# Optimization experiments

Hardware: AMD Instinct MI355X
Metric: run time of the kernel (lower is better)

Reference implementation:

```python
import jax, jax.numpy as jnp
from jax import lax
import numpy as np

D_MODEL = 2048
BATCH = 2
SEQ = 4096
DEPTH = 1

CTX_LEN = 256
GRID_W = 64
D_MIX = D_MODEL
D_LRU = D_MIX // 2
LRU_BLOCKS = 8
LRU_BS = D_LRU // LRU_BLOCKS
CONV_W = 4
LRU_C = 8.0
D_MV = D_MIX - D_LRU
M_HEADS = 8
M_DV = D_MV // M_HEADS
M_DK = M_DV // 2
D_MQK = M_HEADS * M_DK
CHUNK = 128
D_FF = ((8 * D_MODEL // 3 + 255) // 256) * 256
N_MOD = 9
EPS = 1e-6
HALF = 0.5
IN_WIDTHS = (D_LRU, D_LRU, D_MQK, D_MQK, D_MV, D_MV, 4 * M_HEADS)
D_IN = sum(IN_WIDTHS)
SPLITS = [int(s) for s in np.cumsum(IN_WIDTHS)[:-1]]


def rmsnorm(x, g):
    xf = x.astype(jnp.float32)
    y = xf * lax.rsqrt(jnp.mean(xf * xf, axis=-1, keepdims=True) + EPS)
    return (y * g.astype(jnp.float32)).astype(x.dtype)


def modulate(h, shift, scale):
    return h * (1 + scale) + shift


def swiglu(h, w_up, w_down):
    gate, up = jnp.split(h @ w_up, 2, axis=-1)
    return (jax.nn.silu(gate) * up) @ w_down


def centred_conv(x, w, b):
    T = x.shape[1]
    lo = CONV_W // 2
    xp = jnp.pad(x, ((0, 0), (lo, CONV_W - 1 - lo), (0, 0)))
    return b + sum(xp[:, k:k + T] * w[k] for k in range(CONV_W))


def linear_scan(a, bx, h0):
    bx = bx.at[:, 0].add(a[:, 0] * h0)

    def combine(l, r):
        al, bl = l
        ar, br = r
        return al * ar, ar * bl + br

    _, h = lax.associative_scan(combine, (a, bx), axis=1)
    return h


def rglru_dir(xc, w_r, b_r, w_i, b_i, lam, h0):
    B, T, _ = xc.shape
    xb = xc.reshape(B, T, LRU_BLOCKS, LRU_BS)
    r = jax.nn.sigmoid(jnp.einsum('btnc,ncd->btnd', xb, w_r).reshape(B, T, D_LRU) + b_r)
    i = jax.nn.sigmoid(jnp.einsum('btnc,ncd->btnd', xb, w_i).reshape(B, T, D_LRU) + b_i)
    log_a = -LRU_C * r * jax.nn.softplus(-lam.astype(jnp.float32))
    a = jnp.exp(log_a)
    mult = jnp.sqrt(-jnp.expm1(2.0 * log_a))
    return linear_scan(a, mult * i * xc, h0)


def rglru_bidir(u_lat, u_ctx, conv_w, conv_b, w_r, b_r, w_i, b_i, lam):
    f32 = jnp.float32
    xl = centred_conv(u_lat.astype(f32), conv_w, conv_b)
    xc = centred_conv(u_ctx.astype(f32), conv_w, conv_b)
    z = jnp.zeros((xc.shape[0], D_LRU), f32)

    def run(d, seq, h0):
        return rglru_dir(seq, w_r[d], b_r[d], w_i[d], b_i[d], lam[d], h0)

    hc_f = run(0, xc, z)
    hl_f = run(0, xl, hc_f[:, -1])
    hc_b = run(1, xc[:, ::-1], z)
    hl_b = run(1, xl[:, ::-1], hc_b[:, -1])
    return hl_f + hl_b[:, ::-1], hc_f + hc_b[:, ::-1]


def mlstm_dir(q, k, v, ig, fg, state0):
    B, H, T, DK = q.shape
    DV = v.shape[-1]
    nc = T // CHUNK

    def chunks(t):
        t = t.reshape((B, H, nc, CHUNK) + t.shape[3:])
        return jnp.moveaxis(t, 2, 0)

    log_f = jax.nn.log_sigmoid(fg)
    lower = jnp.tril(jnp.ones((CHUNK, CHUNK), dtype=bool))

    def step(state, xs):
        C, n, m = state
        qc, kc, vc, ic, lfc = xs
        bcum = jnp.cumsum(lfc, axis=-1)
        dmat = bcum[..., :, None] - bcum[..., None, :] + ic[..., None, :]
        dmat = jnp.where(lower, dmat, -jnp.inf)
        inter = bcum + m[..., None]
        m_row = jnp.maximum(inter, jnp.max(dmat, axis=-1))
        w = jnp.einsum('bhtk,bhsk->bhts', qc, kc) * jnp.exp(dmat - m_row[..., None])
        s_inter = jnp.exp(inter - m_row)
        num = s_inter[..., None] * jnp.einsum('bhvk,bhtk->bhtv', C, qc) + jnp.einsum('bhts,bhsv->bhtv', w, vc)
        den = s_inter * jnp.einsum('bhk,bhtk->bht', n, qc) + jnp.sum(w, axis=-1)
        h = num / jnp.maximum(jnp.abs(den), jnp.exp(-m_row))[..., None]
        b_last = bcum[..., -1]
        g = b_last[..., None] - bcum + ic
        m_new = jnp.maximum(b_last + m, jnp.max(g, axis=-1))
        decay = jnp.exp(b_last + m - m_new)
        wg = jnp.exp(g - m_new[..., None])
        C_new = decay[..., None, None] * C + jnp.einsum('bhs,bhsv,bhsk->bhvk', wg, vc, kc)
        n_new = decay[..., None] * n + jnp.einsum('bhs,bhsk->bhk', wg, kc)
        return (C_new, n_new, m_new), h

    state, hs = lax.scan(step, state0, (chunks(q), chunks(k), chunks(v), chunks(ig), chunks(log_f)))
    h = jnp.moveaxis(hs, 0, 2).reshape(B, H, T, DV)
    return h, state


def mlstm_prep(q, k, v, gt):
    f32 = jnp.float32
    B, T, _ = q.shape

    def heads(t, d):
        return t.astype(f32).reshape(B, T, M_HEADS, d).transpose(0, 2, 1, 3)

    gates = gt.astype(f32).reshape(B, T, 4, M_HEADS).transpose(2, 0, 3, 1)
    return heads(q, M_DK), heads(k, M_DK) * (M_DK ** -0.5), heads(v, M_DV), gates


def mlstm_bidir(lat, ctx_in):
    ql, kl, vl, gl = lat
    qc, kc, vc, gc = ctx_in
    B = qc.shape[0]
    f32 = jnp.float32
    zero = (jnp.zeros((B, M_HEADS, M_DV, M_DK), f32), jnp.zeros((B, M_HEADS, M_DK), f32),
            jnp.zeros((B, M_HEADS), f32))

    def fl(t):
        return jnp.flip(t, axis=2)

    hc_f, st_f = mlstm_dir(qc, kc, vc, gc[0], gc[1], zero)
    hl_f, _ = mlstm_dir(ql, kl, vl, gl[0], gl[1], st_f)
    hc_b, st_b = mlstm_dir(fl(qc), fl(kc), fl(vc), jnp.flip(gc[2], -1), jnp.flip(gc[3], -1), zero)
    hl_b, _ = mlstm_dir(fl(ql), fl(kl), fl(vl), jnp.flip(gl[2], -1), jnp.flip(gl[3], -1), st_b)
    return hl_f + fl(hl_b), hc_f + fl(hc_b)


def mlstm_headnorm(hh, gain):
    B, H, T, DV = hh.shape
    hh = hh * lax.rsqrt(jnp.mean(hh * hh, axis=-1, keepdims=True) + EPS)
    return hh.transpose(0, 2, 1, 3).reshape(B, T, H * DV) * gain.astype(jnp.float32)


def to_colmajor(t, rows):
    B, T, F = t.shape
    return t.reshape(B, rows, GRID_W, F).transpose(0, 2, 1, 3).reshape(B, T, F)


def from_colmajor(t, rows):
    B, T, F = t.shape
    return t.reshape(B, GRID_W, rows, F).transpose(0, 2, 1, 3).reshape(B, T, F)


def token_mix(h, hc, rows, is_last, w_in, b_mgate, lru_conv_w, lru_conv_b, lru_w_r, lru_b_r,
              lru_w_i, lru_b_i, lru_lam, mlstm_norm, w_out):
    lx, lg, q, k, v, o, gt = jnp.split(h @ w_in, SPLITS, axis=-1)
    lxc, lgc, qc, kc, vc, oc, gtc = jnp.split(hc @ w_in, SPLITS, axis=-1)
    f32 = jnp.float32
    rl, rc = rglru_bidir(lx, lxc, lru_conv_w, lru_conv_b, lru_w_r, lru_b_r, lru_w_i, lru_b_i, lru_lam)
    lru_lat = jax.nn.gelu(lg.astype(f32)) * rl
    cm = lambda t: to_colmajor(t, rows)
    ml, mc = mlstm_bidir(mlstm_prep(cm(q), cm(k), cm(v), cm(gt) + b_mgate),
                         mlstm_prep(qc, kc, vc, gtc + b_mgate))
    mls_lat = from_colmajor(mlstm_headnorm(ml, mlstm_norm), rows) * jax.nn.sigmoid(o.astype(f32))
    y = jnp.concatenate([lru_lat, mls_lat], axis=-1).astype(h.dtype) @ w_out
    if is_last:
        return y, None
    lru_c = jax.nn.gelu(lgc.astype(f32)) * rc
    mls_c = mlstm_headnorm(mc, mlstm_norm) * jax.nn.sigmoid(oc.astype(f32))
    yc = jnp.concatenate([lru_c, mls_c], axis=-1).astype(hc.dtype) @ w_out
    return y, yc


def layer(x, ctx, mod, mod_c, rows, is_last, ffn1_norm, ffn1_w_up, ffn1_w_down, mix_norm, w_in,
          b_mgate, lru_conv_w, lru_conv_b, lru_w_r, lru_b_r, lru_w_i, lru_b_i, lru_lam, mlstm_norm,
          w_out, ffn2_norm, ffn2_w_up, ffn2_w_down):
    sh1, sc1, g1, sh2, sc2, g2, sh3, sc3, g3 = jnp.split(mod, N_MOD, axis=-1)
    csh1, csc1, cg1, csh2, csc2, cg2, csh3, csc3, cg3 = jnp.split(mod_c, N_MOD, axis=-1)
    x = x + HALF * g1 * swiglu(modulate(rmsnorm(x, ffn1_norm), sh1, sc1), ffn1_w_up, ffn1_w_down)
    ctx = ctx + HALF * cg1 * swiglu(modulate(rmsnorm(ctx, ffn1_norm), csh1, csc1), ffn1_w_up, ffn1_w_down)
    h = modulate(rmsnorm(x, mix_norm), sh2, sc2)
    hc = modulate(rmsnorm(ctx, mix_norm), csh2, csc2)
    y, yc = token_mix(h, hc, rows, is_last, w_in, b_mgate, lru_conv_w, lru_conv_b, lru_w_r, lru_b_r,
                      lru_w_i, lru_b_i, lru_lam, mlstm_norm, w_out)
    x = x + g2 * y
    x = x + HALF * g3 * swiglu(modulate(rmsnorm(x, ffn2_norm), sh3, sc3), ffn2_w_up, ffn2_w_down)
    if not is_last:
        ctx = ctx + cg2 * yc
        ctx = ctx + HALF * cg3 * swiglu(modulate(rmsnorm(ctx, ffn2_norm), csh3, csc3), ffn2_w_up, ffn2_w_down)
    return x, ctx


def setup_inputs(seed: int = 0) -> dict:
    key = jax.random.key(seed)
    ks = jax.random.split(key, 32)
    f32 = jnp.float32

    def nrm(k, shape, s):
        return jax.random.normal(k, shape, f32) * s

    x = nrm(ks[0], (BATCH, SEQ, D_MODEL), 1.0)
    c = nrm(ks[1], (BATCH, D_MODEL), 1.0)
    ctx = nrm(ks[2], (BATCH, CTX_LEN, D_MODEL), 1.0)
    c_ctx = nrm(ks[3], (D_MODEL,), 1.0)
    ada_w = nrm(ks[4], (DEPTH, D_MODEL, N_MOD * D_MODEL), 0.5 * D_MODEL ** -0.5)
    ada_b = nrm(ks[5], (DEPTH, N_MOD * D_MODEL), 0.01)
    ffn1_norm = 1.0 + nrm(ks[6], (DEPTH, D_MODEL), 0.01)
    ffn1_w_up = nrm(ks[7], (DEPTH, D_MODEL, 2 * D_FF), D_MODEL ** -0.5)
    ffn1_w_down = nrm(ks[8], (DEPTH, D_FF, D_MODEL), D_FF ** -0.5)
    mix_norm = 1.0 + nrm(ks[9], (DEPTH, D_MODEL), 0.01)
    w_in = nrm(ks[10], (DEPTH, D_MODEL, D_IN), D_MODEL ** -0.5)
    f_off = jnp.stack([jnp.zeros((M_HEADS,), f32), jnp.linspace(3.0, 6.0, M_HEADS, dtype=f32)])
    b_mgate = (nrm(ks[11], (DEPTH, 2, 2, M_HEADS), 0.1) + f_off).reshape(DEPTH, 4 * M_HEADS)
    lru_conv_w = nrm(ks[12], (DEPTH, CONV_W, D_LRU), CONV_W ** -0.5)
    lru_conv_b = nrm(ks[13], (DEPTH, D_LRU), 0.01)
    lru_w_r = nrm(ks[14], (DEPTH, 2, LRU_BLOCKS, LRU_BS, LRU_BS), LRU_BS ** -0.5)
    lru_b_r = nrm(ks[15], (DEPTH, 2, D_LRU), 0.01)
    lru_w_i = nrm(ks[16], (DEPTH, 2, LRU_BLOCKS, LRU_BS, LRU_BS), LRU_BS ** -0.5)
    lru_b_i = nrm(ks[17], (DEPTH, 2, D_LRU), 0.01)
    a0 = jax.random.uniform(ks[18], (DEPTH, 2, D_LRU), f32, minval=0.9, maxval=0.999)
    lru_lam = jnp.log(a0) - jnp.log1p(-a0)
    mlstm_norm = 1.0 + nrm(ks[19], (DEPTH, D_MV), 0.01)
    w_out = nrm(ks[20], (DEPTH, D_MIX, D_MODEL), D_MIX ** -0.5)
    ffn2_norm = 1.0 + nrm(ks[21], (DEPTH, D_MODEL), 0.01)
    ffn2_w_up = nrm(ks[22], (DEPTH, D_MODEL, 2 * D_FF), D_MODEL ** -0.5)
# ... rest of the reference not shown
```

## Files before the change

kernel.hip:

```cpp
#include <hip/hip_runtime.h>
#include <hip/hip_cooperative_groups.h>
#include <cstdio>
#include <cstdint>
namespace cg = cooperative_groups;
#define STAGE 99
namespace pg8 {
#define PG8_LAS __attribute__((address_space(3)))
typedef unsigned short bf16_t;
typedef short bf16x8 __attribute__((ext_vector_type(8)));
typedef float f32x4 __attribute__((ext_vector_type(4)));
typedef unsigned u32x4 __attribute__((ext_vector_type(4)));
constexpr int BM = 256, BK = 64, HALF = 128, HTB = HALF * BK * 2  , STAGE_BYTES = 8 * HTB, NXCD = 8, WGM = 8;

__host__ __device__ __forceinline__ int lds_byte(int r, int c) { const int st = (r >> 4) * 2 + (c >> 5), rr = r & 15, cc = c & 31, ob = rr * 64 + cc * 2; return st * 1024 + (ob ^ (((ob >> 9) & 1) << 5)); }
__host__ __device__ __forceinline__ void stage_rc(int b, int& R, int& C) { const int st = b / 1024, sb = b % 1024, swz = sb ^ (((sb >> 9) & 1) << 5); R = (st >> 1) * 16 + swz / 64; C = (st & 1) * 32 + (swz % 64) / 2; }
__host__ __device__ __forceinline__ int perm32(int rho) { const int n = rho >> 4, i = rho & 15; return 8 * (i >> 2) + 4 * n + (i & 3); }

struct Unit { int pm, pn; };
struct Gemm { const bf16_t* A; const bf16_t* Bt; int M, N, K; };

struct StaticOrder {
    int nM, nN, nwg, G, c;
    __host__ __device__ void init(int M, int N, int G_, int c_) { nM = M / BM; nN = N / BM; nwg = nM * nN; G = G_; c = c_; }
    __host__ __device__ bool next(int i, Unit& u) const {
        const long L = (long)i * G + c; if (L >= nwg) return false;
        int wgid = (int)L; { const int q = nwg / NXCD, r = nwg % NXCD, xcd = wgid % NXCD, off = wgid / NXCD; wgid = (xcd < r ? xcd * (q + 1) : r * (q + 1) + (xcd - r) * q) + off; }
        const int nig = WGM * nN, gid = wgid / nig, fm = gid * WGM, gsz = (nM - fm) < WGM ? (nM - fm) : WGM;
        u.pm = fm + ((wgid % nig) % gsz); u.pn = (wgid % nig) / gsz; return true;
    }
    __device__ __forceinline__ void a_ready(const Unit&) const {}
    __device__ __forceinline__ void done(const Unit&) const {}
};

__device__ __forceinline__ unsigned cvt_pk_bf16(float lo, float hi) { unsigned r; asm volatile("v_cvt_pk_bf16_f32 %0, %1, %2" : "=v"(r) : "v"(lo), "v"(hi)); return r; }
typedef float f32x2 __attribute__((ext_vector_type(2)));
__device__ __forceinline__ f32x2 gelu_pk(f32x2 v) {
    const f32x2 av = __builtin_elementwise_abs(v), d = av * 0.2316418882f + 1.0f;
    f32x2 t; t.x = __builtin_amdgcn_rcpf(d.x); t.y = __builtin_amdgcn_rcpf(d.y);
    f32x2 q = t * 0.5307027145f + (-0.7265760135f); q = q * t + 0.7107068705f; q = q * t + (-0.142248368f); q = q * t + 0.127414796f; q = q * t;
    const f32x2 s = (v * v) * (-0.72134752044f);
    f32x2 e; e.x = __builtin_amdgcn_exp2f(s.x); e.y = __builtin_amdgcn_exp2f(s.y);
    const f32x2 m = v * (q * e), r = v - m;
    f32x2 o; o.x = v.x < 0.f ? m.x : r.x; o.y = v.y < 0.f ? m.y : r.y; return o;
}

template <class Epi, class Sched, bool ALIGN_EPI = false, bool SP2 = false>
__device__ __forceinline__ void gemm_phase(PG8_LAS unsigned char* lds, const Gemm g, const Sched& S, const Epi& E) {
    const int tid = threadIdx.x, wid = __builtin_amdgcn_readfirstlane(tid >> 6), lane = tid & 63, wr = wid >> 2, wc = wid & 3, fr = lane & 15, fq = lane >> 4;
    const int K = g.K, nt = K / BK;
    unsigned voffA[2], voffB[2];
#pragma unroll
    for (int i = 0; i < 2; ++i) { int R, C; stage_rc(tid * 16 + i * 8192, R, C); const int Rb = Epi::PERM ? ((R & ~31) + perm32(R & 31)) : R;
        voffA[i] = (unsigned)(R * K + C) * 2u; voffB[i] = (unsigned)(Rb * K + C) * 2u; }
    const size_t kstep = (size_t)(BK * 2);
    const size_t hstep = (size_t)HALF * K * 2;
    const size_t tstep = 2 * hstep;
    const unsigned ldsw = (unsigned)wid * 1024u;
    const int aoff = lds_byte(wr * 64 + fr, fq * 8), boff = lds_byte(wc * 32 + fr, fq * 8);
#define PG8_SA(b, h) (((b) * 2 + (h)) * HTB)
#define PG8_SB(b, h) ((4 + (b) * 2 + (h)) * HTB)
#define PG8_STAGE(bufoff, gbase, voff) do { _Pragma("unroll") for (int _i = 0; _i < 2; ++_i) \
        __builtin_amdgcn_global_load_lds((const unsigned*)((const char*)(gbase) + (voff)[_i]), (PG8_LAS unsigned*)(lds + (bufoff) + ldsw + _i * 8192), 16, 0, 0); } while (0)
#define PG8_LDA(dst, b, h) do { _Pragma("unroll") for (int m = 0; m < 4; ++m) _Pragma("unroll") for (int k = 0; k < 2; ++k) dst[m][k] = *(const PG8_LAS bf16x8*)(lds + PG8_SA(b, h) + aoff + m * 2048 + k * 1024); } while (0)
#define PG8_LDB(dst, b, h) do { _Pragma("unroll") for (int n = 0; n < 2; ++n) _Pragma("unroll") for (int k = 0; k < 2; ++k) dst[n][k] = *(const PG8_LAS bf16x8*)(lds + PG8_SB(b, h) + boff + n * 2048 + k * 1024); } while (0)
#define PG8_MMA(ai, bj, At, Bt) do { __builtin_amdgcn_s_setprio(1); _Pragma("unroll") for (int m = 0; m < 4; ++m) _Pragma("unroll") for (int n = 0; n < 2; ++n) _Pragma("unroll") for (int k = 0; k < 2; ++k) \
        acc[ai][bj][m][n] = __builtin_amdgcn_mfma_f32_16x16x32_bf16(Bt[n][k], At[m][k], acc[ai][bj][m][n], 0, 0, 0); __builtin_amdgcn_s_setprio(0); } while (0)
#define PG8_WAIT_V(n) asm volatile("s_waitcnt vmcnt(" #n ")" ::: "memory")
#define PG8_WAIT_L(n) asm volatile("s_waitcnt lgkmcnt(" #n ")" ::: "memory")
#define PG8_BAR __builtin_amdgcn_s_barrier()
#define PG8_SCHED __builtin_amdgcn_sched_barrier(0)
    Unit cur, nxt; int ui = 0;
    if (!S.next(0, cur)) return;
    f32x4 acc[2][2][4][2];
#pragma unroll
    for (int a = 0; a < 2; ++a)
#pragma unroll
        for (int b = 0; b < 2; ++b)
#pragma unroll
            for (int m = 0; m < 4; ++m)
#pragma unroll
                for (int n = 0; n < 2; ++n) acc[a][b][m][n] = (f32x4){0.f, 0.f, 0.f, 0.f};
    bf16x8 At[4][2], B0[2][2], B1[2][2];
    const char* cA = (const char*)g.A + (size_t)cur.pm * tstep; const char* cB = (const char*)g.Bt + (size_t)cur.pn * tstep;
    S.a_ready(cur);
    if constexpr (SP2) {
        PG8_STAGE(PG8_SB(0, 0), cB, voffB); PG8_STAGE(PG8_SB(0, 1), cB + hstep, voffB); PG8_STAGE(PG8_SA(0, 0), cA, voffA); PG8_STAGE(PG8_SA(0, 1), cA + hstep, voffA);
        if (wr == 1) PG8_BAR;
        PG8_WAIT_V(2); PG8_BAR;
        PG8_STAGE(PG8_SB(1, 0), cB + kstep, voffB); PG8_STAGE(PG8_SA(1, 0), cA + kstep, voffA); PG8_STAGE(PG8_SB(1, 1), cB + hstep + kstep, voffB);
        PG8_WAIT_V(6); PG8_BAR;
    } else {
        PG8_STAGE(PG8_SB(0, 0), cB, voffB); PG8_STAGE(PG8_SA(0, 0), cA, voffA); PG8_STAGE(PG8_SB(0, 1), cB + hstep, voffB); PG8_STAGE(PG8_SA(0, 1), cA + hstep, voffA);
        if (wr == 1) PG8_BAR;
        PG8_WAIT_V(4); PG8_BAR;
        PG8_STAGE(PG8_SB(1, 0), cB + kstep, voffB); PG8_STAGE(PG8_SA(1, 0), cA + kstep, voffA); PG8_STAGE(PG8_SB(1, 1), cB + hstep + kstep, voffB);
        PG8_WAIT_V(6); PG8_BAR;
    }
    for (;;) {
        const bool has_next = S.next(ui + 1, nxt);
        const char* nA = has_next ? (const char*)g.A + (size_t)nxt.pm * tstep : cA; const char* nB = has_next ? (const char*)g.Bt + (size_t)nxt.pn * tstep : cB;
        for (int t = 0; t < nt; t += 2) {
            const bool last = (t == nt - 2);
            const char* a1 = cA + (size_t)(t + 1) * kstep;
            const char* a2 = last ? nA : cA + (size_t)(t + 2) * kstep; const char* b2 = last ? nB : cB + (size_t)(t + 2) * kstep;
            const char* a3 = a2 + kstep; const char* b3 = b2 + kstep;
            if (last && has_next) S.a_ready(nxt);
            if constexpr (SP2) {
            PG8_LDB(B0, 0, 0); PG8_LDB(B1, 0, 1); PG8_SCHED; PG8_LDA(At, 0, 0); PG8_STAGE(PG8_SA(1, 1), a1 + hstep, voffA);
            PG8_WAIT_V(8); PG8_WAIT_L(0); PG8_BAR; PG8_MMA(0, 0, At, B0); PG8_MMA(0, 1, At, B1); PG8_BAR; PG8_SCHED;
            PG8_LDA(At, 0, 1); PG8_STAGE(PG8_SB(0, 0), b2, voffB); PG8_STAGE(PG8_SB(0, 1), b2 + hstep, voffB); PG8_STAGE(PG8_SA(0, 0), a2, voffA);
            PG8_WAIT_V(8); PG8_WAIT_L(0); PG8_BAR; PG8_MMA(1, 0, At, B0); PG8_MMA(1, 1, At, B1); PG8_BAR; PG8_SCHED;
            PG8_LDB(B0, 1, 0); PG8_LDB(B1, 1, 1); PG8_SCHED; PG8_LDA(At, 1, 0); PG8_STAGE(PG8_SA(0, 1), a2 + hstep, voffA);
            PG8_WAIT_V(8); PG8_WAIT_L(0); PG8_BAR; PG8_MMA(0, 0, At, B0); PG8_MMA(0, 1, At, B1); PG8_BAR; PG8_SCHED;
            PG8_LDA(At, 1, 1); PG8_STAGE(PG8_SB(1, 0), b3, voffB); PG8_STAGE(PG8_SB(1, 1), b3 + hstep, voffB); PG8_STAGE(PG8_SA(1, 0), a3, voffA);
            PG8_WAIT_V(8); PG8_WAIT_L(0); PG8_BAR; PG8_MMA(1, 0, At, B0); PG8_MMA(1, 1, At, B1); PG8_BAR; PG8_SCHED;
            } else {
            PG8_LDB(B0, 0, 0); PG8_SCHED; PG8_LDA(At, 0, 0); PG8_STAGE(PG8_SA(1, 1), a1 + hstep, voffA);
            PG8_WAIT_L(8); PG8_BAR; PG8_WAIT_L(0); PG8_MMA(0, 0, At, B0); PG8_BAR; PG8_SCHED;
            PG8_LDB(B1, 0, 1); PG8_STAGE(PG8_SB(0, 0), b2, voffB);
            PG8_BAR; PG8_WAIT_L(0); PG8_MMA(0, 1, At, B1); PG8_BAR;
            PG8_LDA(At, 0, 1); PG8_STAGE(PG8_SA(0, 0), a2, voffA);
            PG8_BAR; PG8_WAIT_L(0); PG8_MMA(1, 0, At, B0); PG8_BAR; PG8_SCHED;
            PG8_STAGE(PG8_SB(0, 1), b2 + hstep, voffB);
            PG8_WAIT_V(6); PG8_BAR; PG8_MMA(1, 1, At, B1); PG8_BAR;
            PG8_LDB(B0, 1, 0); PG8_SCHED; PG8_LDA(At, 1, 0); PG8_STAGE(PG8_SA(0, 1), a2 + hstep, voffA);
            PG8_WAIT_L(8); PG8_BAR; PG8_WAIT_L(0); PG8_MMA(0, 0, At, B0); PG8_BAR; PG8_SCHED;
            PG8_LDB(B1, 1, 1); PG8_STAGE(PG8_SB(1, 0), b3, voffB);
            PG8_BAR; PG8_WAIT_L(0); PG8_MMA(0, 1, At, B1); PG8_BAR;
            PG8_LDA(At, 1, 1); PG8_STAGE(PG8_SA(1, 0), a3, voffA);
            PG8_BAR; PG8_WAIT_L(0); PG8_MMA(1, 0, At, B0); PG8_BAR; PG8_SCHED;
            PG8_STAGE(PG8_SB(1, 1), b3 + hstep, voffB);
            PG8_WAIT_V(6); PG8_BAR; PG8_MMA(1, 1, At, B1); PG8_BAR;
            }
        }
        if constexpr (ALIGN_EPI) { if (wr == 0) PG8_BAR; }
        if constexpr (!Epi::AFTER_DRAIN) { E(acc, cur, wr, wc, fr, fq); S.done(cur); }
        if (!has_next) break;
#pragma unroll
        for (int a = 0; a < 2; ++a)
#pragma unroll
            for (int b = 0; b < 2; ++b)
#pragma unroll
                for (int m = 0; m < 4; ++m)
#pragma unroll
                    for (int n = 0; n < 2; ++n) acc[a][b][m][n] = (f32x4){0.f, 0.f, 0.f, 0.f};
        cur = nxt; cA = nA; cB = nB; ++ui;
        if constexpr (ALIGN_EPI) { if (wr == 1) PG8_BAR; }
    }
    PG8_WAIT_V(0);
    if constexpr (!ALIGN_EPI) { if (wr == 0) PG8_BAR; }
    PG8_BAR;
    if constexpr (Epi::AFTER_DRAIN) { E.fused(acc, cur, wr, wc, fr, fq, lds, wid, lane); S.done(cur); }
#undef PG8_SA
#undef PG8_SB
#undef PG8_STAGE
#undef PG8_LDA
#undef PG8_LDB
#undef PG8_MMA
#undef PG8_WAIT_V
#undef PG8_WAIT_L
#undef PG8_BAR
#undef PG8_SCHED
}
}
using pg8::bf16_t; using pg8::bf16x8; using pg8::f32x4; using pg8::u32x4;

constexpr int NTHR = 512, LDS_BYTES = 147456;
constexpr int D = 2048, SEQ = 4096, BATCH = 2, CTXL = 256, DFF = 5632, DIN = 5152, DINP = 5376;
constexpr int ML = BATCH * SEQ, MC = BATCH * CTXL, MT = ML + MC;
constexpr int NMOD = 9 * D;
constexpr float EPS = 1e-6f;
constexpr int PC_LX = 0, PC_LG = 1024, PC_Q = 2048, PC_K = 2560, PC_V = 3072, PC_O = 4096, PC_GT = 5120;
constexpr size_t MiB = 1u << 20;
constexpr size_t WS_MOD = 0, WS_WG = 1 * MiB, WS_WUP1 = 2 * MiB, WS_WDN1 = 46 * MiB, WS_WIN = 68 * MiB, WS_WOUT = 89 * MiB, WS_WUP2 = 97 * MiB, WS_WDN2 = 141 * MiB,
    WS_XN = 163 * MiB, WS_ACT = 197 * MiB  , WS_X = 291 * MiB, WS_G = 359 * MiB, WS_HL = 361 * MiB, WS_AC = 393 * MiB,
    WS_CSUM = 425 * MiB, WS_CARRY = 428 * MiB, WS_CST = 429 * MiB, WS_MSC = 464 * MiB, WS_YA = 465 * MiB, WS_CPREV = 497 * MiB, WS_END = 530 * MiB;
constexpr int CSTE = 8256;

struct Args { const float* in[25]; float* out; unsigned char* ws; };

__device__ __forceinline__ unsigned pk2(float lo, float hi) { return pg8::cvt_pk_bf16(lo, hi); }
__device__ __forceinline__ unsigned short f2bf(float f) { return (unsigned short)(pg8::cvt_pk_bf16(f, 0.f) & 0xffffu); }
__device__ __forceinline__ float bflo(unsigned w) { return __uint_as_float(w << 16); }
__device__ __forceinline__ float bfhi(unsigned w) { return __uint_as_float(w & 0xffff0000u); }
__device__ __forceinline__ float bf2f(unsigned short h) { return __uint_as_float((unsigned)h << 16); }
__device__ __forceinline__ float sigmoidf_(float x) { return 1.0f / (1.0f + __expf(-x)); }
__device__ __forceinline__ float siluf_(float x) { return x / (1.0f + __expf(-x)); }
__device__ __forceinline__ float logsigmoidf_(float x) { return fminf(x, 0.f) - log1pf(__expf(-fabsf(x))); }
__device__ __forceinline__ float gelu_tanhf_(float x) { const float u = 0.7978845608028654f * (x + 0.044715f * x * x * x); return 0.5f * x * (1.0f + tanhf(u)); }
__device__ __forceinline__ float wave_sum(float v) {
#pragma unroll
    for (int o = 1; o < 64; o <<= 1) v += __shfl_xor(v, o);
    return v;
}
__device__ __forceinline__ float wave_max(float v) {
#pragma unroll
    for (int o = 1; o < 64; o <<= 1) v = fmaxf(v, __shfl_xor(v, o));
    return v;
}
__device__ __forceinline__ float wave_incl_sum(float v, int lane) {
#pragma unroll
    for (int o = 1; o < 64; o <<= 1) { const float t = __shfl_up(v, o); if (lane >= o) v += t; }
    return v;
}
__device__ __forceinline__ float wave_incl_max(float v, int lane) {
#pragma unroll
    for (int o = 1; o < 64; o <<= 1) { const float t = __shfl_up(v, o); if (lane >= o) v = fmaxf(v, t); }
    return v;
}
__device__ __forceinline__ bf16x8 pack8(const float* p) {
    const f32x4 a = *(const f32x4*)p, b = *(const f32x4*)(p + 4);
    u32x4 w; w.x = pk2(a.x, a.y); w.y = pk2(a.z, a.w); w.z = pk2(b.x, b.y); w.w = pk2(b.z, b.w);
    return __builtin_bit_cast(bf16x8, w);
}
#define MFMA16(a, b, c) __builtin_amdgcn_mfma_f32_16x16x32_bf16((a), (b), (c), 0, 0, 0)

struct EpiSwiglu {
    static constexpr bool PERM = true, AFTER_DRAIN = false;
    bf16_t* O; int ldc;
    __device__ __forceinline__ void operator()(const f32x4 (&acc)[2][2][4][2], const pg8::Unit& u, int wr, int wc, int fr, int fq) const {
        const int row0 = u.pm * 256 + wr * 64 + fr, col0 = u.pn * 128 + wc * 32 + 8 * fq;
#pragma unroll
        for (int ai = 0; ai < 2; ++ai)
#pragma unroll
            for (int m = 0; m < 4; ++m) {
                bf16_t* rowp = O + (size_t)(row0 + ai * 128 + m * 16) * ldc + col0;
                const f32x4 g0 = acc[ai][0][m][0], g1 = acc[ai][0][m][1], u0 = acc[ai][1][m][0], u1 = acc[ai][1][m][1];
                u32x4 w;
                w.x = pk2(siluf_(g0[0]) * u0[0], siluf_(g0[1]) * u0[1]); w.y = pk2(siluf_(g0[2]) * u0[2], siluf_(g0[3]) * u0[3]);
                w.z = pk2(siluf_(g1[0]) * u1[0], siluf_(g1[1]) * u1[1]); w.w = pk2(siluf_(g1[2]) * u1[2], siluf_(g1[3]) * u1[3]);
                *(u32x4*)rowp = w;
            }
    }
};
struct EpiResid {
    static constexpr bool PERM = false, AFTER_DRAIN = false;
    const float* baseL; const float* baseC; float* out; const float* mod; int goff; float scale;
    __device__ __forceinline__ void operator()(const f32x4 (&acc)[2][2][4][2], const pg8::Unit& u, int wr, int wc, int fr, int fq) const {
        const int rowt = u.pm * 256; const int mr = rowt < ML ? (rowt >> 12) : 2;
        const float* bp = rowt < ML ? baseL : baseC - (size_t)ML * D;
        const float* gp = mod + (size_t)mr * NMOD + goff;
        const int col0 = u.pn * 256 + wc * 32 + 4 * fq;
#pragma unroll
        for (int bj = 0; bj < 2; ++bj)
#pragma unroll
            for (int n = 0; n < 2; ++n) {
                const int c = col0 + bj * 128 + n * 16;
                const f32x4 gv = *(const f32x4*)(gp + c) * scale;
#pragma unroll
                for (int ai = 0; ai < 2; ++ai)
#pragma unroll
                    for (int m = 0; m < 4; ++m) {
                        const size_t off = (size_t)(rowt + ai * 128 + wr * 64 + m * 16 + fr) * D + c;
                        const f32x4 bs = *(const f32x4*)(bp + off);
                        *(f32x4*)(out + off) = bs + gv * acc[ai][bj][m][n];
                    }
                asm volatile("" ::: "memory");
            }
    }
};
struct EpiInProj {
    static constexpr bool PERM = true, AFTER_DRAIN = false;
    bf16_t* P; float* G; const float* bm;
    __device__ __forceinline__ void operator()(const f32x4 (&acc)[2][2][4][2], const pg8::Unit& u, int wr, int wc, int fr, int fq) const {
        const int row0 = u.pm * 256 + wr * 64 + fr, col0 = u.pn * 256 + wc * 32 + 8 * fq;
        const bool gates = (u.pn == PC_GT / 256) && (wc == 0);
#pragma unroll
        for (int ai = 0; ai < 2; ++ai)
#pragma unroll
            for (int m = 0; m < 4; ++m) {
                const int row = row0 + ai * 128 + m * 16;
                bf16_t* rowp = P + (size_t)row * DINP + col0;
#pragma unroll
                for (int bj = 0; bj < 2; ++bj) {
                    const f32x4 v0 = acc[ai][bj][m][0], v1 = acc[ai][bj][m][1];
                    u32x4 w; w.x = pk2(v0[0], v0[1]); w.y = pk2(v0[2], v0[3]); w.z = pk2(v1[0], v1[1]); w.w = pk2(v1[2], v1[3]);
                    *(u32x4*)(rowp + bj * 128) = w;
                }
                if (gates) {
                    const f32x4 b0 = *(const f32x4*)(bm + 8 * fq), b1 = *(const f32x4*)(bm + 8 * fq + 4);
                    *(f32x4*)(G + (size_t)row * 32 + 8 * fq) = acc[ai][0][m][0] + b0;
                    *(f32x4*)(G + (size_t)row * 32 + 8 * fq + 4) = acc[ai][0][m][1] + b1;
                }
            }
    }
};

__device__ __forceinline__ void transpose_item(const float* __restrict__ W, int K, int N, bf16_t* __restrict__ WT, int k0, int n0, int drow0, float* scr, int lane) {
#pragma unroll 8
    for (int i = 0; i < 32; ++i) { const int kk = 2 * i + (lane >> 5); scr[kk * 33 + (lane & 31)] = W[(size_t)(k0 + kk) * N + n0 + (lane & 31)]; }
    __builtin_amdgcn_s_waitcnt(0); asm volatile("" ::: "memory");
    const int c = lane & 7;
#pragma unroll
    for (int j = 0; j < 4; ++j) { const int n = (lane >> 3) + 8 * j; const float* s = scr + (8 * c) * 33 + n;
        u32x4 o; o.x = pk2(s[0 * 33], s[1 * 33]); o.y = pk2(s[2 * 33], s[3 * 33]); o.z = pk2(s[4 * 33], s[5 * 33]); o.w = pk2(s[6 * 33], s[7 * 33]);
        *(u32x4*)(WT + (size_t)(drow0 + n) * K + k0 + 8 * c) = o; }
    __builtin_amdgcn_s_waitcnt(0); asm volatile("" ::: "memory");
}
__device__ __forceinline__ int swiglu_row(int n0) {
    return n0 < DFF ? 256 * (n0 >> 7) + (n0 & 127) : 256 * ((n0 - DFF) >> 7) + 128 + ((n0 - DFF) & 127);
}
constexpr int T_UP = 32 * 352, T_DN = 88 * 64, T_IN = 32 * 161, T_OUT = 32 * 64, T_G = 256;
constexpr int T_ALL = 2 * T_UP + 2 * T_DN + T_IN + T_OUT + T_G;
__device__ __forceinline__ void p0_item(const Args& a, int it, float* scr, int lane) {
    unsigned char* ws = a.ws;
    if (it < 2 * T_UP) { const int w = it >= T_UP; const int r = it - w * T_UP; const int kb = r / 352, nb = r % 352;
        transpose_item(a.in[w ? 22 : 7], D, 2 * DFF, (bf16_t*)(ws + (w ? WS_WUP2 : WS_WUP1)), 64 * kb, 32 * nb, swiglu_row(32 * nb), scr, lane); return; }
    it -= 2 * T_UP;
    if (it < 2 * T_DN) { const int w = it >= T_DN; const int r = it - w * T_DN; const int kb = r / 64, nb = r % 64;
        transpose_item(a.in[w ? 23 : 8], DFF, D, (bf16_t*)(ws + (w ? WS_WDN2 : WS_WDN1)), 64 * kb, 32 * nb, 32 * nb, scr, lane); return; }
    it -= 2 * T_DN;
    if (it < T_IN) { const int kb = it / 161, nb = it % 161; transpose_item(a.in[10], D, DIN, (bf16_t*)(ws + WS_WIN), 64 * kb, 32 * nb, 32 * nb, scr, lane); return; }
    it -= T_IN;
    if (it < T_OUT) { const int kb = it / 64, nb = it % 64; transpose_item(a.in[20], D, D, (bf16_t*)(ws + WS_WOUT), 64 * kb, 32 * nb, 32 * nb, scr, lane); return; }
    it -= T_OUT;
    { const int mi = it >> 3, sub = it & 7, g = mi >> 4, d = (mi >> 3) & 1, n = mi & 7;
      transpose_item(a.in[g ? 16 : 14] + (size_t)(d * 8 + n) * 16384, 128, 128, (bf16_t*)(ws + WS_WG) + (size_t)((n * 2 + d) * 2 + g) * 16384, 64 * (sub >> 2), 32 * (sub & 3), 32 * (sub & 3), scr, lane); }
}
__device__ __forceinline__ void phase0(const Args& a, unsigned char* lds, int tid, int lane, int wave) {
    const int G = gridDim.x, bx = blockIdx.x;
    float* sc = (float*)lds;
    float* red = (float*)(lds + 24576);
    float* mod = (float*)(a.ws + WS_MOD);
    if (bx < 144) {
        for (int i = tid; i < 3 * D; i += NTHR) { const int r = i >> 11, k = i & 2047; const float c = r < 2 ? a.in[1][r * D + k] : a.in[3][k]; sc[i] = siluf_(c); }
        __syncthreads();
        for (int it = bx; it < 144; it += G) {
            const float* w = a.in[4] + (size_t)(wave * 256) * NMOD + it * 128 + 2 * lane;
            float a00 = 0.f, a01 = 0.f, a10 = 0.f, a11 = 0.f, a20 = 0.f, a21 = 0.f;
#pragma unroll 8
            for (int k = 0; k < 256; ++k) {
                const float2 wv = *(const float2*)(w + (size_t)k * NMOD);
// ... 257 lines not shown
#undef MROW
}

__device__ __forceinline__ void mlstm_state_scan(const Args& a, int gtid, int nthr) {
    const float* __restrict__ CST = (const float*)(a.ws + WS_CST);
    const float* __restrict__ MSC = (const float*)(a.ws + WS_MSC);
    float* __restrict__ CPREV = (float*)(a.ws + WS_CPREV);
    float* __restrict__ MPREV = (float*)(a.ws + WS_MSC + 65536);
    for (int idx = gtid; idx < 32 * CSTE; idx += nthr) {
        const int chain = idx / CSTE, e = idx - chain * CSTE, d = chain & 1;
        float tv[34];
#pragma unroll
        for (int s = 0; s < 34; ++s) { const int cidx = d == 0 ? s : (s < 2 ? 1 - s : 35 - s); tv[s] = CST[(size_t)(chain * 34 + cidx) * CSTE + e]; }
        float val = 0.f, m = 0.f;
#pragma unroll
        for (int s = 0; s < 34; ++s) {
            const int cidx = d == 0 ? s : (s < 2 ? 1 - s : 35 - s);
            const float mloc = MSC[(size_t)(chain * 34 + cidx) * 2], bl = MSC[(size_t)(chain * 34 + cidx) * 2 + 1];
            if (cidx >= 2) { CPREV[(size_t)(chain * 32 + cidx - 2) * CSTE + e] = val; if (e == 0) MPREV[chain * 32 + cidx - 2] = m; }
            const float mn = fmaxf(bl + m, mloc);
            val = __expf(bl + m - mn) * val + __expf(mloc - mn) * tv[s]; m = mn;
        }
    }
}

__device__ __forceinline__ void mlstm_out_item(unsigned char* lds, int item, const Args& a, int tid, int lane, int wave) {
    const bf16_t* P = (const bf16_t*)(a.ws + WS_ACT);
    const float* Gt = (const float*)(a.ws + WS_G);
    const float* CPREV = (const float*)(a.ws + WS_CPREV); const float* MPREV = (const float*)(a.ws + WS_MSC + 65536);
    bf16_t* YA = (bf16_t*)(a.ws + WS_YA);
    bf16_t* Qs = (bf16_t*)lds;
    bf16_t* Ks = (bf16_t*)(lds + 18432);
    bf16_t* VT = (bf16_t*)(lds + 36864);
    bf16_t* Ws = (bf16_t*)(lds + 71680);
    bf16_t* Cs = (bf16_t*)(lds + 106496);
    float* BC = (float*)(lds + 127232);
    float* UU = (float*)(lds + 127232 + 1024);
    float* MM = (float*)(lds + 127232 + 2048);
    float* MP = (float*)(lds + 127232 + 3072);
    const int c = item & 31, bh = item >> 5, h = bh & 7, b = bh >> 3;
    const int chain0 = (b * 8 + h) * 2;
    if (wave < 2) {
        const int d = wave; const float mprev = MPREV[(chain0 + d) * 32 + c];
        const int j0 = d ? 127 - 2 * lane : 2 * lane, j1 = d ? 126 - 2 * lane : 2 * lane + 1;
        const float* g0p = Gt + (size_t)mrow_lat(b, c * 128 + j0) * 32 + h; const float* g1p = Gt + (size_t)mrow_lat(b, c * 128 + j1) * 32 + h;
        const float ig0 = g0p[(2 * d) * 8], fg0 = g0p[(2 * d + 1) * 8], ig1 = g1p[(2 * d) * 8], fg1 = g1p[(2 * d + 1) * 8];
        const float l0 = logsigmoidf_(fg0), l1 = logsigmoidf_(fg1);
        const float s1 = l0 + l1, incl = wave_incl_sum(s1, lane), excl = incl - s1, bc0 = excl + l0, bc1 = excl + s1;
        const float u0 = ig0 - bc0, u1 = ig1 - bc1;
        const float p1 = fmaxf(u0, u1), inclm = wave_incl_max(p1, lane);
        float exclm = __shfl_up(inclm, 1); if (lane == 0) exclm = -INFINITY;
        BC[d * 128 + j0] = bc0; BC[d * 128 + j1] = bc1; UU[d * 128 + j0] = u0; UU[d * 128 + j1] = u1;
        MM[d * 128 + j0] = fmaxf(mprev, fmaxf(exclm, u0)); MM[d * 128 + j1] = fmaxf(mprev, fmaxf(exclm, p1));
        if (lane == 0) MP[d] = mprev;
    }
    {
        const int j = tid >> 2, q4 = tid & 3; const size_t prow = (size_t)mrow_lat(b, c * 128 + j) * DINP;
        const u32x4* qs_ = (const u32x4*)(P + prow + PC_Q + h * 64 + q4 * 16);
        *(u32x4*)(Qs + j * 72 + q4 * 16) = qs_[0]; *(u32x4*)(Qs + j * 72 + q4 * 16 + 8) = qs_[1];
        const u32x4* ks_ = (const u32x4*)(P + prow + PC_K + h * 64 + q4 * 16);
#pragma unroll
        for (int cc = 0; cc < 2; ++cc) { const u32x4 x = ks_[cc]; u32x4 y;
            y.x = pk2(bflo(x.x) * 0.125f, bfhi(x.x) * 0.125f); y.y = pk2(bflo(x.y) * 0.125f, bfhi(x.y) * 0.125f); y.z = pk2(bflo(x.z) * 0.125f, bfhi(x.z) * 0.125f); y.w = pk2(bflo(x.w) * 0.125f, bfhi(x.w) * 0.125f);
            *(u32x4*)(Ks + j * 72 + q4 * 16 + cc * 8) = y; }
        const u32x4* vs = (const u32x4*)(P + prow + PC_V + h * 128 + q4 * 32);
#pragma unroll
        for (int cc = 0; cc < 4; ++cc) { const u32x4 x = vs[cc]; const unsigned xw[4] = {x.x, x.y, x.z, x.w};
#pragma unroll
            for (int i = 0; i < 4; ++i) { VT[(q4 * 32 + cc * 8 + 2 * i) * 136 + j] = (bf16_t)(xw[i] & 0xffffu); VT[(q4 * 32 + cc * 8 + 2 * i + 1) * 136 + j] = (bf16_t)(xw[i] >> 16); } }
    }
    for (int i = tid; i < 540; i += NTHR) ((unsigned*)(Cs + 129 * 72))[i] = 0u;
    __syncthreads();
    const int fr = lane & 15, fq = lane >> 4, trow = 16 * wave + 4 * fq;
    f32x4 S[8];
#pragma unroll
    for (int nt = 0; nt < 8; ++nt) S[nt] = (f32x4){0.f, 0.f, 0.f, 0.f};
#pragma unroll
    for (int ks = 0; ks < 2; ++ks) {
        const bf16x8 A = *(const bf16x8*)(Qs + (16 * wave + fr) * 72 + ks * 32 + fq * 8);
#pragma unroll
        for (int nt = 0; nt < 8; ++nt) { const bf16x8 B = *(const bf16x8*)(Ks + (16 * nt + fr) * 72 + ks * 32 + fq * 8); S[nt] = MFMA16(A, B, S[nt]); }
    }
    f32x4 hsum[8];
#pragma unroll
    for (int nt = 0; nt < 8; ++nt) hsum[nt] = (f32x4){0.f, 0.f, 0.f, 0.f};
#pragma unroll 1
    for (int d = 0; d < 2; ++d) {
        { const f32x4* src = (const f32x4*)(CPREV + (size_t)((chain0 + d) * 32 + c) * CSTE);
          for (int i = tid; i < CSTE / 4; i += NTHR) { const f32x4 x = src[i]; const int e = i * 4, v = e >> 6, k = e & 63;
              *(unsigned long long*)(Cs + v * 72 + k) = (unsigned long long)pk2(x.x, x.y) | ((unsigned long long)pk2(x.z, x.w) << 32); } }
        float Mt[4], den2[4];
#pragma unroll
        for (int i = 0; i < 4; ++i) { Mt[i] = MM[d * 128 + trow + i]; den2[i] = 0.f; }
#pragma unroll
        for (int nt = 0; nt < 8; ++nt) {
            const int s = 16 * nt + fr; const float us = UU[d * 128 + s];
#pragma unroll
            for (int i = 0; i < 4; ++i) { const int t = trow + i; const bool ok = d ? (s >= t) : (s <= t);
                const float wv = ok ? S[nt][i] * __expf(us - Mt[i]) : 0.f; den2[i] += wv; Ws[t * 136 + s] = f2bf(wv); }
        }
#pragma unroll
        for (int i = 0; i < 4; ++i) { float v = den2[i]; v += __shfl_xor(v, 1); v += __shfl_xor(v, 2); v += __shfl_xor(v, 4); v += __shfl_xor(v, 8); den2[i] = v; }
        __syncthreads();
        f32x4 O[9];
#pragma unroll
        for (int nt = 0; nt < 9; ++nt) O[nt] = (f32x4){0.f, 0.f, 0.f, 0.f};
#pragma unroll
        for (int ks = 0; ks < 2; ++ks) {
            const bf16x8 A = *(const bf16x8*)(Qs + (16 * wave + fr) * 72 + ks * 32 + fq * 8);
#pragma unroll
            for (int nt = 0; nt < 9; ++nt) { const bf16x8 B = *(const bf16x8*)(Cs + (16 * nt + fr) * 72 + ks * 32 + fq * 8); O[nt] = MFMA16(A, B, O[nt]); }
        }
        const float mprev = MP[d];
        float si[4], den1[4];
#pragma unroll
        for (int i = 0; i < 4; ++i) { si[i] = __expf(mprev - Mt[i]); den1[i] = __shfl(O[8][i], lane & 48); }
#pragma unroll
        for (int nt = 0; nt < 8; ++nt)
#pragma unroll
            for (int i = 0; i < 4; ++i) O[nt][i] *= si[i];
#pragma unroll
        for (int ks = 0; ks < 4; ++ks) {
            const bf16x8 A = *(const bf16x8*)(Ws + (16 * wave + fr) * 136 + ks * 32 + fq * 8);
#pragma unroll
            for (int nt = 0; nt < 8; ++nt) { const bf16x8 B = *(const bf16x8*)(VT + (16 * nt + fr) * 136 + ks * 32 + fq * 8); O[nt] = MFMA16(A, B, O[nt]); }
        }
#pragma unroll
        for (int i = 0; i < 4; ++i) {
            const float den = si[i] * den1[i] + den2[i];
            const float dn = fmaxf(fabsf(den), __expf(-(BC[d * 128 + trow + i] + Mt[i])));
            const float inv = 1.0f / dn;
#pragma unroll
            for (int nt = 0; nt < 8; ++nt) hsum[nt][i] += O[nt][i] * inv;
        }
        __syncthreads();
    }
    const float* gain = a.in[19] + h * 128;
#pragma unroll
    for (int i = 0; i < 4; ++i) {
        float ss = 0.f;
#pragma unroll
        for (int nt = 0; nt < 8; ++nt) ss += hsum[nt][i] * hsum[nt][i];
        ss += __shfl_xor(ss, 1); ss += __shfl_xor(ss, 2); ss += __shfl_xor(ss, 4); ss += __shfl_xor(ss, 8);
        const float rinv = 1.0f / sqrtf(ss * (1.0f / 128.0f) + EPS);
        const size_t row = (size_t)mrow_lat(b, c * 128 + trow + i);
#pragma unroll
        for (int nt = 0; nt < 8; ++nt) { const int v = 16 * nt + fr;
            const float o = bf2f(P[row * DINP + PC_O + h * 128 + v]);
            YA[row * D + 1024 + h * 128 + v] = f2bf(hsum[nt][i] * rinv * gain[v] * sigmoidf_(o)); }
    }
    __syncthreads();
}

#ifndef STAGE
#define STAGE 99
#endif
__global__ void __launch_bounds__(NTHR, 2) mega(Args a) {
    extern __shared__ __attribute__((aligned(16))) unsigned char lds[];
    cg::grid_group grid = cg::this_grid();
    const int tid = threadIdx.x, lane = tid & 63, wave = __builtin_amdgcn_readfirstlane(tid >> 6);
    const int G = gridDim.x, gw = blockIdx.x * 8 + wave, NGW = G * 8;
    unsigned char* ws = a.ws;
    float* mod = (float*)(ws + WS_MOD);
    bf16_t* XN = (bf16_t*)(ws + WS_XN);
    bf16_t* ACT = (bf16_t*)(ws + WS_ACT);
    bf16_t* P = (bf16_t*)(ws + WS_ACT);
    float* X = (float*)(ws + WS_X);
    PG8_LAS unsigned char* ldsl = (PG8_LAS unsigned char*)lds;

    phase0(a, lds, tid, lane, wave);
    grid.sync();
    norm_mod_rows(a.in[0], a.in[2], MT, a.in[6], mod, 0, XN, gw, NGW, lane);
    grid.sync();
    { pg8::Gemm g{XN, (const bf16_t*)(ws + WS_WUP1), MT, 2 * DFF, D}; pg8::StaticOrder S; S.init(MT, 2 * DFF, G, (int)blockIdx.x);
      EpiSwiglu E{ACT, DFF}; pg8::gemm_phase<EpiSwiglu, pg8::StaticOrder, true, true>(ldsl, g, S, E); }
    grid.sync();
    { pg8::Gemm g{ACT, (const bf16_t*)(ws + WS_WDN1), MT, D, DFF}; pg8::StaticOrder S; S.init(MT, D, G, (int)blockIdx.x);
      EpiResid E{a.in[0], a.in[2], X, mod, 2 * D, 0.5f}; pg8::gemm_phase<EpiResid, pg8::StaticOrder, true, true>(ldsl, g, S, E); }
    grid.sync();
#if STAGE >= 2
    norm_mod_rows(X, X + (size_t)ML * D, MT, a.in[9], mod, 1, XN, gw, NGW, lane);
    grid.sync();
    { pg8::Gemm g{XN, (const bf16_t*)(ws + WS_WIN), MT, DINP, D}; pg8::StaticOrder S; S.init(MT, DINP, G, (int)blockIdx.x);
      EpiInProj E{P, (float*)(ws + WS_G), a.in[11]}; pg8::gemm_phase<EpiInProj, pg8::StaticOrder, true, true>(ldsl, g, S, E); }
    grid.sync();
    for (int it = blockIdx.x; it < 1088 + 544; it += G) {
        if (it < 1088) lru_local_item(lds, it, a, tid, lane, wave);
        else mlstm_local_item(lds, it - 1088, a, tid, lane, wave);
    }
    grid.sync();
    lru_carry(a, blockIdx.x * NTHR + tid, G * NTHR);
    mlstm_state_scan(a, blockIdx.x * NTHR + tid, G * NTHR);
    grid.sync();
    for (int it = blockIdx.x; it < 512; it += G) mlstm_out_item(lds, it, a, tid, lane, wave);
    lru_combine_rows(a, gw, NGW, lane);
    grid.sync();
    { pg8::Gemm g{(const bf16_t*)(ws + WS_YA), (const bf16_t*)(ws + WS_WOUT), ML, D, D}; pg8::StaticOrder S; S.init(ML, D, G, (int)blockIdx.x);
      EpiResid E{X, X, X, mod, 5 * D, 1.0f}; pg8::gemm_phase<EpiResid, pg8::StaticOrder, true, true>(ldsl, g, S, E); }
    grid.sync();
#endif
#if STAGE >= 3
    norm_mod_rows(X, X, ML, a.in[21], mod, 2, XN, gw, NGW, lane);
    grid.sync();
    { pg8::Gemm g{XN, (const bf16_t*)(ws + WS_WUP2), ML, 2 * DFF, D}; pg8::StaticOrder S; S.init(ML, 2 * DFF, G, (int)blockIdx.x);
      EpiSwiglu E{ACT, DFF}; pg8::gemm_phase<EpiSwiglu, pg8::StaticOrder, true, true>(ldsl, g, S, E); }
    grid.sync();
    { pg8::Gemm g{ACT, (const bf16_t*)(ws + WS_WDN2), ML, D, DFF}; pg8::StaticOrder S; S.init(ML, D, G, (int)blockIdx.x);
      EpiResid E{X, X, X, mod, 8 * D, 0.5f}; pg8::gemm_phase<EpiResid, pg8::StaticOrder, true, true>(ldsl, g, S, E); }
    grid.sync();
#endif
    final_norm_rows(X, a.in[24], a.out, gw, NGW, lane);
}

extern "C" void kernel_launch(void* const* d_in, const int* in_sizes, int n_in, void* d_out, int out_size, void* d_ws, size_t ws_size, hipStream_t stream) {
    static int grid = 0;
    if (grid == 0) {
        if (n_in != 25 || out_size != ML * D || ws_size < WS_END) { fprintf(stderr, "kernel_launch: unexpected shapes (n_in %d out %d ws %zu)\n", n_in, out_size, ws_size); grid = -1; return; }
        int dev = 0, cus = 0, per_cu = 0;
        hipGetDevice(&dev);
        hipDeviceGetAttribute(&cus, hipDeviceAttributeMultiprocessorCount, dev);
        hipFuncSetAttribute((const void*)mega, hipFuncAttributeMaxDynamicSharedMemorySize, LDS_BYTES);
        hipOccupancyMaxActiveBlocksPerMultiprocessor(&per_cu, (const void*)mega, NTHR, LDS_BYTES);
        if (per_cu < 1) fprintf(stderr, "kernel_launch: occupancy query says %d blocks per CU\n", per_cu);
        (void)hipGetLastError();
        grid = cus;
    }
    if (grid < 0) return;
    Args a{};
    for (int i = 0; i < 25; ++i) a.in[i] = (const float*)d_in[i];
    a.out = (float*)d_out; a.ws = (unsigned char*)d_ws;
    void* args[] = {&a};
    hipError_t e = hipLaunchCooperativeKernel((const void*)mega, dim3(grid), dim3(NTHR), args, LDS_BYTES, stream);
    if (e != hipSuccess) fprintf(stderr, "cooperative launch failed: %s (grid %d)\n", hipGetErrorString(e), grid);
}
```

Measured before the change: 2.086 ms.

## Replace cooperative grid.sync with hierarchical per-XCD atomic barrier

Swaps every cooperative-groups grid.sync for a custom two-level barrier. Blocks first count arrivals within their XCD, then one leader per XCD joins a top-level counter and releases its peers through a per-XCD generation word. The aim is to cut the cost of the many grid-wide syncs in the megakernel by keeping most atomics local to each XCD. In exchange it adds a per-launch memset of the barrier words, spin loops with timeout escape hatches, and PROBE-guarded timing blocks that are off by default.

Measured after the change: 1.795 ms. 13.9% less time.

```diff
diff --git a/kernel.hip b/kernel.hip
--- a/kernel.hip
+++ b/kernel.hip
@@ -4,6 +4,7 @@
 #include <cstdint>
 namespace cg = cooperative_groups;
 #define STAGE 99
+#define PROBE 0
 namespace pg8 {
 #define PG8_LAS __attribute__((address_space(3)))
 typedef unsigned short bf16_t;
@@ -163,6 +164,74 @@
 #undef PG8_SCHED
 }
 }
+#define LAS __attribute__((address_space(3)))
+#define XB_TMO      128
+#define XB_XCNT(j)  (256  + 64 * (j))
+#define XB_XSUB(j)  (1280 + 64 * (j))
+#define XB_XGEN(j)  (2304 + 64 * (j))
+#define XB_TOP      3328
+#define XB_TOPGEN   3392
+#define XCD_BAR_WORDS 3456
+#define XB_SPIN_CAP (1u << 18)
+
+__device__ __forceinline__ unsigned xb_ld(unsigned* p)              { return __hip_atomic_load(p, __ATOMIC_RELAXED, __HIP_MEMORY_SCOPE_AGENT); }
+__device__ __forceinline__ unsigned xb_add(unsigned* p, unsigned v) { return __hip_atomic_fetch_add(p, v, __ATOMIC_RELAXED, __HIP_MEMORY_SCOPE_AGENT); }
+__device__ __forceinline__ unsigned xb_xcc_id() { return (unsigned)__builtin_amdgcn_s_getreg((3 << 11) | 20) & 0xFu; }
+#define XB_SPIN(cond, bar) do { unsigned _sp = 0; while (cond) { __builtin_amdgcn_s_sleep(1); \
+    if ((++_sp & 255u) == 0u) { if (xb_ld(&(bar)[XB_TMO])) break; if (_sp > XB_SPIN_CAP) { atomicAdd(&(bar)[XB_TMO], 1u); break; } } } } while (0)
+
+struct XcdBarrier {
+    unsigned* bar; unsigned x;
+    volatile LAS unsigned* st;
+};
+
+__device__ __forceinline__ XcdBarrier xcd_barrier_post(unsigned* bar, volatile LAS unsigned* st) {
+    XcdBarrier b; b.bar = bar; b.x = xb_xcc_id(); b.st = st;
+    if (threadIdx.x == 0) (void)xb_add(&bar[XB_XCNT(b.x)], 1u);
+    return b;
+}
+__device__ __forceinline__ void xcd_barrier_complete(unsigned* bar, unsigned x, unsigned& nloc, unsigned& nx) {
+    const unsigned G = gridDim.x * gridDim.y * gridDim.z;
+    unsigned sum, cnt, mine, sp = 0u;
+    for (;;) {
+        sum = 0u; cnt = 0u; mine = 0u;
+#pragma unroll
+        for (unsigned j = 0; j < 16; ++j) { const unsigned c = xb_ld(&bar[XB_XCNT(j)]); sum += c; cnt += (c > 0u) ? 1u : 0u; mine = (j == x) ? c : mine; }
+        if (sum == G) break;
+        __builtin_amdgcn_s_sleep(1);
+        if ((++sp & 255u) == 0u) { if (xb_ld(&bar[XB_TMO])) break; if (sp > XB_SPIN_CAP) { atomicAdd(&bar[XB_TMO], 1u); break; } }
+    }
+    nloc = mine > 0u ? mine : 1u; nx = cnt > 0u ? cnt : 1u;
+}
+
+__device__ __forceinline__ void xcd_barrier(const XcdBarrier& b) {
+    asm volatile("s_waitcnt vmcnt(0)" ::: "memory");
+    __syncthreads();
+    if (threadIdx.x == 0) {
+        unsigned* bar = b.bar;
+        __builtin_amdgcn_s_waitcnt(0);
+        unsigned nloc = b.st[0], nx = b.st[1];
+        if (nloc == 0u) { xcd_barrier_complete(bar, b.x, nloc, nx); b.st[0] = nloc; b.st[1] = nx; }
+        const unsigned old = xb_add(&bar[XB_XSUB(b.x)], 1u);
+        const unsigned gen = old / nloc;
+        if (old + 1u == (gen + 1u) * nloc) {
+            __builtin_amdgcn_fence(__ATOMIC_RELEASE, "agent");
+            asm volatile("s_waitcnt vmcnt(0)" ::: "memory");
+            const unsigned og = xb_add(&bar[XB_TOP], 1u);
+            const unsigned tg = og / nx;
+            if (og + 1u == (tg + 1u) * nx) xb_add(&bar[XB_TOPGEN], 1u);
+            else XB_SPIN(xb_ld(&bar[XB_TOPGEN]) == tg, bar);
+            __builtin_amdgcn_fence(__ATOMIC_ACQUIRE, "agent");
+            xb_add(&bar[XB_XGEN(b.x)], 1u);
+            asm volatile("s_waitcnt vmcnt(0)" ::: "memory");
+        } else {
+            XB_SPIN(xb_ld(&bar[XB_XGEN(b.x)]) == gen, bar);
+            __builtin_amdgcn_fence(__ATOMIC_ACQUIRE, "agent");
+            asm volatile("s_waitcnt vmcnt(0)" ::: "memory");
+        }
+    }
+    __syncthreads();
+}
 using pg8::bf16_t; using pg8::bf16x8; using pg8::f32x4; using pg8::u32x4;
 
 constexpr int NTHR = 512, LDS_BYTES = 147456;
@@ -177,7 +246,8 @@
     WS_CSUM = 425 * MiB, WS_CARRY = 428 * MiB, WS_CST = 429 * MiB, WS_MSC = 464 * MiB, WS_YA = 465 * MiB, WS_CPREV = 497 * MiB, WS_END = 530 * MiB;
 constexpr int CSTE = 8256;
 
-struct Args { const float* in[25]; float* out; unsigned char* ws; };
+struct Args { const float* in[25]; float* out; unsigned char* ws; int never, pad; };
+constexpr size_t WS_BAR = WS_MOD + 512 * 1024;
 
 __device__ __forceinline__ unsigned pk2(float lo, float hi) { return pg8::cvt_pk_bf16(lo, hi); }
 __device__ __forceinline__ unsigned short f2bf(float f) { return (unsigned short)(pg8::cvt_pk_bf16(f, 0.f) & 0xffffu); }
@@ -741,6 +811,9 @@
     __syncthreads();
 }
 
+#ifndef PROBE
+#define PROBE 0
+#endif
 #ifndef STAGE
 #define STAGE 99
 #endif
@@ -756,47 +829,82 @@
     bf16_t* P = (bf16_t*)(ws + WS_ACT);
     float* X = (float*)(ws + WS_X);
     PG8_LAS unsigned char* ldsl = (PG8_LAS unsigned char*)lds;
+    volatile LAS unsigned* MISC = (volatile LAS unsigned*)(ldsl + (LDS_BYTES - 64));
+    if (tid < 16) MISC[tid] = 0u;
+    __syncthreads();
+    const XcdBarrier xbar = xcd_barrier_post((unsigned*)(ws + WS_BAR), MISC + 8);
+    if (a.never) grid.sync();
+#define GSYNC() xcd_barrier(xbar)
 
     phase0(a, lds, tid, lane, wave);
-    grid.sync();
+    GSYNC();
+#if PROBE == 6
+    for (int i = 0; i < 10; ++i) GSYNC();
+#endif
+#if PROBE == 1
+    phase0(a, lds, tid, lane, wave);
+    GSYNC();
+#endif
     norm_mod_rows(a.in[0], a.in[2], MT, a.in[6], mod, 0, XN, gw, NGW, lane);
-    grid.sync();
+    GSYNC();
     { pg8::Gemm g{XN, (const bf16_t*)(ws + WS_WUP1), MT, 2 * DFF, D}; pg8::StaticOrder S; S.init(MT, 2 * DFF, G, (int)blockIdx.x);
       EpiSwiglu E{ACT, DFF}; pg8::gemm_phase<EpiSwiglu, pg8::StaticOrder, true, true>(ldsl, g, S, E); }
-    grid.sync();
+    GSYNC();
+#if PROBE == 2
+    { pg8::Gemm g{XN, (const bf16_t*)(ws + WS_WUP1), MT, 2 * DFF, D}; pg8::StaticOrder S; S.init(MT, 2 * DFF, G, (int)blockIdx.x);
+      EpiSwiglu E{ACT, DFF}; pg8::gemm_phase<EpiSwiglu, pg8::StaticOrder, true, true>(ldsl, g, S, E); }
+    GSYNC();
+#endif
     { pg8::Gemm g{ACT, (const bf16_t*)(ws + WS_WDN1), MT, D, DFF}; pg8::StaticOrder S; S.init(MT, D, G, (int)blockIdx.x);
       EpiResid E{a.in[0], a.in[2], X, mod, 2 * D, 0.5f}; pg8::gemm_phase<EpiResid, pg8::StaticOrder, true, true>(ldsl, g, S, E); }
-    grid.sync();
+    GSYNC();
 #if STAGE >= 2
     norm_mod_rows(X, X + (size_t)ML * D, MT, a.in[9], mod, 1, XN, gw, NGW, lane);
-    grid.sync();
+    GSYNC();
     { pg8::Gemm g{XN, (const bf16_t*)(ws + WS_WIN), MT, DINP, D}; pg8::StaticOrder S; S.init(MT, DINP, G, (int)blockIdx.x);
       EpiInProj E{P, (float*)(ws + WS_G), a.in[11]}; pg8::gemm_phase<EpiInProj, pg8::StaticOrder, true, true>(ldsl, g, S, E); }
-    grid.sync();
+    GSYNC();
     for (int it = blockIdx.x; it < 1088 + 544; it += G) {
         if (it < 1088) lru_local_item(lds, it, a, tid, lane, wave);
         else mlstm_local_item(lds, it - 1088, a, tid, lane, wave);
     }
-    grid.sync();
+    GSYNC();
     lru_carry(a, blockIdx.x * NTHR + tid, G * NTHR);
     mlstm_state_scan(a, blockIdx.x * NTHR + tid, G * NTHR);
-    grid.sync();
+    GSYNC();
     for (int it = blockIdx.x; it < 512; it += G) mlstm_out_item(lds, it, a, tid, lane, wave);
     lru_combine_rows(a, gw, NGW, lane);
-    grid.sync();
+    GSYNC();
+#if PROBE == 3
+    for (int it = blockIdx.x; it < 1088 + 544; it += G) {
+        if (it < 1088) lru_local_item(lds, it, a, tid, lane, wave);
+        else mlstm_local_item(lds, it - 1088, a, tid, lane, wave);
+    }
+    GSYNC();
+#endif
+#if PROBE == 4
+    lru_carry(a, blockIdx.x * NTHR + tid, G * NTHR);
+    mlstm_state_scan(a, blockIdx.x * NTHR + tid, G * NTHR);
+    GSYNC();
+#endif
+#if PROBE == 5
+    for (int it = blockIdx.x; it < 512; it += G) mlstm_out_item(lds, it, a, tid, lane, wave);
+    lru_combine_rows(a, gw, NGW, lane);
+    GSYNC();
+#endif
     { pg8::Gemm g{(const bf16_t*)(ws + WS_YA), (const bf16_t*)(ws + WS_WOUT), ML, D, D}; pg8::StaticOrder S; S.init(ML, D, G, (int)blockIdx.x);
       EpiResid E{X, X, X, mod, 5 * D, 1.0f}; pg8::gemm_phase<EpiResid, pg8::StaticOrder, true, true>(ldsl, g, S, E); }
-    grid.sync();
+    GSYNC();
 #endif
 #if STAGE >= 3
     norm_mod_rows(X, X, ML, a.in[21], mod, 2, XN, gw, NGW, lane);
-    grid.sync();
+    GSYNC();
     { pg8::Gemm g{XN, (const bf16_t*)(ws + WS_WUP2), ML, 2 * DFF, D}; pg8::StaticOrder S; S.init(ML, 2 * DFF, G, (int)blockIdx.x);
       EpiSwiglu E{ACT, DFF}; pg8::gemm_phase<EpiSwiglu, pg8::StaticOrder, true, true>(ldsl, g, S, E); }
-    grid.sync();
+    GSYNC();
     { pg8::Gemm g{ACT, (const bf16_t*)(ws + WS_WDN2), ML, D, DFF}; pg8::StaticOrder S; S.init(ML, D, G, (int)blockIdx.x);
       EpiResid E{X, X, X, mod, 8 * D, 0.5f}; pg8::gemm_phase<EpiResid, pg8::StaticOrder, true, true>(ldsl, g, S, E); }
-    grid.sync();
+    GSYNC();
 #endif
     final_norm_rows(X, a.in[24], a.out, gw, NGW, lane);
 }
@@ -815,6 +923,7 @@
         grid = cus;
     }
     if (grid < 0) return;
+    if (hipMemsetAsync((char*)d_ws + WS_BAR, 0, 16384, stream) != hipSuccess) { fprintf(stderr, "kernel_launch: memset of the barrier words failed\n"); return; }
     Args a{};
     for (int i = 0; i < 25; ++i) a.in[i] = (const float*)d_in[i];
     a.out = (float*)d_out; a.ws = (unsigned char*)d_ws;
```
